# Optimization experiments

Hardware: AMD Instinct MI355X
Metric: run time of the kernel (lower is better)

Reference implementation:

```python
"""Hybrid autoregressive decoder trunk: DEPTH layers of
  x = x + 1/2 * SwiGLU_1(RMSNorm(x))                         (macaron half-step before mixing)
  u = RMSNorm(x); z = u @ W_in   (columns partitioned among pooling, GLA, SSM and the 3 branch gates)
  y_pool = causal multi-scale pooling mixer (4 channel groups, trailing windows 2/4/8/16)
  y_gla  = chunked gated linear attention (4 heads, low-rank forget gate, output gate)
  y_ssm  = S5-style complex-diagonal SSM (groups of 16 channels, 64 complex states each) + GLU
  x = x + (sum_b sigmoid(gate_b(u)) * (y_b @ W_br[b])) @ W_out
  x = x + 1/2 * SwiGLU_2(RMSNorm(x))                         (macaron half-step after mixing)
followed by one final RMSNorm.
Input x: (BATCH, SEQ, D_MODEL) float32; output: (BATCH, SEQ, D_MODEL).
"""
import jax
import jax.numpy as jnp
from jax import lax
import numpy as np

D_MODEL = 2048
BATCH = 4
SEQ = 4096
DEPTH = 2

D_FF = ((8 * D_MODEL // 3 + 255) // 256) * 256
EPS = 1e-6
POOL_WIDTH = D_MODEL // 4
POOL_WINDOWS = (2, 4, 8, 16)
POOL_GROUP = POOL_WIDTH // len(POOL_WINDOWS)
GLA_HEADS = 4
GLA_WIDTH = D_MODEL // 2
GLA_DK = GLA_WIDTH // 2 // GLA_HEADS
GLA_DV = GLA_WIDTH // GLA_HEADS
GLA_GATE_RANK = 16
GLA_TAU = 16.0
GLA_CHUNK = 64
SSM_WIDTH = D_MODEL // 4
SSM_GROUP = 16
SSM_GROUPS = SSM_WIDTH // SSM_GROUP
SSM_STATE = 64
DT_MIN = 1e-3
DT_MAX = 1e-1
N_BRANCH = 3
MIX_WIDTH = POOL_WIDTH + GLA_WIDTH + SSM_WIDTH
IN_SIZES = (POOL_WIDTH, GLA_HEADS * GLA_DK, GLA_HEADS * GLA_DK, GLA_WIDTH, GLA_WIDTH,
            GLA_GATE_RANK, SSM_WIDTH, N_BRANCH * D_MODEL)
IN_WIDTH = sum(IN_SIZES)


def rms_norm(x, g):
    xf = x.astype(jnp.float32)
    y = xf * lax.rsqrt(jnp.mean(xf * xf, axis=-1, keepdims=True) + EPS)
    return (y * g.astype(jnp.float32)).astype(x.dtype)


def swiglu(x, w_gate, w_up, w_down):
    return (jax.nn.silu(x @ w_gate) * (x @ w_up)) @ w_down


def split_columns(z):
    idx = np.cumsum(IN_SIZES)[:-1].tolist()
    return jnp.split(z, idx, axis=-1)


def pool_mixer(x, w_group, scale):
    """x: (B,S,POOL_WIDTH). Per group: trailing mean over window w (cumulative-sum form,
    count excludes positions before the sequence start) minus the token, then a per-group
    linear map and a per-channel scale."""
    B, S, _ = x.shape
    xf = x.astype(jnp.float32).reshape(B, S, len(POOL_WINDOWS), POOL_GROUP)
    csum = jnp.cumsum(xf, axis=1)
    pos = jnp.arange(1, S + 1, dtype=jnp.float32)
    means = []
    for i, w in enumerate(POOL_WINDOWS):
        c = csum[:, :, i]
        lagged = jnp.pad(c, ((0, 0), (w, 0), (0, 0)))[:, :S]
        means.append((c - lagged) / jnp.minimum(pos, float(w))[:, None])
    mean = jnp.stack(means, axis=2)
    mixed = jnp.einsum('bsgc,gcd->bsgd', mean - xf, w_group.astype(jnp.float32))
    return (mixed.reshape(B, S, POOL_WIDTH) * scale.astype(jnp.float32)).astype(x.dtype)


def gla_mixer(q, k, v, r, gate_lr, w_gate2, gate_bias, norm_gain):
    """Chunked gated linear attention. q,k: (B,S,H*dk); v,r: (B,S,H*dv); gate_lr: (B,S,rank).
    S_t = diag(alpha_t) S_{t-1} + k_t^T v_t, o_t = q_t S_t, alpha_t = sigmoid(.)^(1/tau)."""
    B, S, _ = q.shape
    H, C = GLA_HEADS, GLA_CHUNK
    N = S // C
    f32 = jnp.float32
    log_a = jax.nn.log_sigmoid((gate_lr @ w_gate2 + gate_bias).astype(f32)) / GLA_TAU

    def chunks(t, d):
        return t.reshape(B, N, C, H, d).transpose(0, 3, 1, 2, 4)

    qc = chunks(q.astype(f32), GLA_DK) * (GLA_DK ** -0.5)
    kc = chunks(k.astype(f32), GLA_DK)
    vc = chunks(v.astype(f32), GLA_DV)
    bc = jnp.cumsum(chunks(log_a, GLA_DK), axis=3)
    b_last = bc[:, :, :, C - 1:C, :]
    b_mid = bc[:, :, :, C // 2 - 1:C // 2, :]
    causal = jnp.tril(jnp.ones((C, C), dtype=bool))
    scores = jnp.einsum('bhnid,bhnjd->bhnij', qc * jnp.exp(bc - b_mid), kc * jnp.exp(b_mid - bc))
    scores = jnp.where(causal, scores, 0.0)
    o_intra = jnp.einsum('bhnij,bhnjv->bhniv', scores, vc)
    q_dec = qc * jnp.exp(bc)
    kv = jnp.einsum('bhncd,bhncv->nbhdv', kc * jnp.exp(b_last - bc), vc)
    chunk_decay = jnp.exp(b_last[:, :, :, 0, :]).transpose(2, 0, 1, 3)

    def step(state, inp):
        dec, kv_n = inp
        return dec[..., None] * state + kv_n, state

    _, states = lax.scan(step, jnp.zeros((B, H, GLA_DK, GLA_DV), f32), (chunk_decay, kv))
    o_inter = jnp.einsum('bhncd,nbhdv->bhncv', q_dec, states)
    o = (o_intra + o_inter).transpose(0, 2, 3, 1, 4).reshape(B, S, H, GLA_DV)
    o = o * lax.rsqrt(jnp.mean(o * o, axis=-1, keepdims=True) + EPS)
    o = o.reshape(B, S, GLA_WIDTH) * norm_gain.astype(f32)
    return (o * jax.nn.silu(r.astype(f32))).astype(q.dtype)


def s5_mixer(x, a_re, a_im, log_dt, b_re, b_im, c_re, c_im, d, w_glu):
    """x: (B,S,SSM_WIDTH). Each group of 16 channels drives one 64-dim complex-diagonal state
    (MIMO). ZOH: A_bar = exp(dt*A), B_bar = (A_bar - 1)/A * B. y = Re(C h) + D x, then GLU."""
    B, S, _ = x.shape
    f32 = jnp.float32
    a_re, a_im = a_re.astype(f32), a_im.astype(f32)
    b_re, b_im = b_re.astype(f32), b_im.astype(f32)
    xf = x.astype(f32)
    xg = xf.reshape(B, S, SSM_GROUPS, SSM_GROUP)
    dt = jnp.exp(log_dt.astype(f32))[:, None]
    mag = jnp.exp(dt * a_re)
    ab_re = mag * jnp.cos(dt * a_im)
    ab_im = mag * jnp.sin(dt * a_im)
    den = a_re * a_re + a_im * a_im
    f_re = ((ab_re - 1.0) * a_re + ab_im * a_im) / den
    f_im = (ab_im * a_re - (ab_re - 1.0) * a_im) / den
    bb_re = f_re[..., None] * b_re - f_im[..., None] * b_im
    bb_im = f_re[..., None] * b_im + f_im[..., None] * b_re
    u_re = jnp.einsum('bsgh,gph->bsgp', xg, bb_re)
    u_im = jnp.einsum('bsgh,gph->bsgp', xg, bb_im)

    def combine(e1, e2):
        a1r, a1i, h1r, h1i = e1
        a2r, a2i, h2r, h2i = e2
        return (a2r * a1r - a2i * a1i, a2r * a1i + a2i * a1r,
                a2r * h1r - a2i * h1i + h2r, a2r * h1i + a2i * h1r + h2i)

    def scan_one(ur, ui):
        ar = jnp.broadcast_to(ab_re, ur.shape)
        ai = jnp.broadcast_to(ab_im, ur.shape)
        _, _, hr, hi = lax.associative_scan(combine, (ar, ai, ur, ui), axis=0)
        return hr, hi

    h_re, h_im = jax.vmap(scan_one)(u_re, u_im)
    y = (jnp.einsum('bsgp,ghp->bsgh', h_re, c_re.astype(f32))
         - jnp.einsum('bsgp,ghp->bsgh', h_im, c_im.astype(f32)))
    y = y.reshape(B, S, SSM_WIDTH) + d.astype(f32) * xf
    y = jax.nn.gelu(y)
    y = y * jax.nn.sigmoid(y @ w_glu.astype(f32))
    return y.astype(x.dtype)


def _normal(key, shape, std):
    return jax.random.normal(key, shape, jnp.float32) * std


def setup_inputs(seed: int = 0) -> dict:
    key = jax.random.key(seed)
    k = jax.random.split(key, 32)
    L, D, F = DEPTH, D_MODEL, D_FF
    G, P, HG = SSM_GROUPS, SSM_STATE, SSM_GROUP
    nq = len(POOL_WINDOWS)
    a_im = jnp.pi * jnp.arange(P, dtype=jnp.float32)
    return {
        'x': _normal(k[0], (BATCH, SEQ, D), 1.0),
        'ffn1_norm': 1.0 + _normal(k[1], (L, D), 0.02),
        'ffn1_w_gate': _normal(k[2], (L, D, F), D ** -0.5),
        'ffn1_w_up': _normal(k[3], (L, D, F), D ** -0.5),
        'ffn1_w_down': _normal(k[4], (L, F, D), F ** -0.5),
        'mix_norm': 1.0 + _normal(k[5], (L, D), 0.02),
        'w_in': _normal(k[6], (L, D, IN_WIDTH), D ** -0.5),
        'pool_w': _normal(k[7], (L, nq, POOL_GROUP, POOL_GROUP), POOL_GROUP ** -0.5),
        'pool_scale': 1.0 + _normal(k[8], (L, POOL_WIDTH), 0.1),
        'gla_w_gate2': _normal(k[9], (L, GLA_GATE_RANK, GLA_HEADS * GLA_DK), GLA_GATE_RANK ** -0.5),
        'gla_gate_bias': _normal(k[10], (L, GLA_HEADS * GLA_DK), 0.01),
        'gla_norm': 1.0 + _normal(k[11], (L, GLA_WIDTH), 0.02),
        'ssm_a_re': -0.5 + _normal(k[12], (L, G, P), 0.01),
        'ssm_a_im': a_im + _normal(k[13], (L, G, P), 0.01),
        'ssm_log_dt': jax.random.uniform(k[14], (L, G), jnp.float32,
                                         float(np.log(DT_MIN)), float(np.log(DT_MAX))),
        'ssm_b_re': _normal(k[15], (L, G, P, HG), (2 * HG) ** -0.5),
        'ssm_b_im': _normal(k[16], (L, G, P, HG), (2 * HG) ** -0.5),
        'ssm_c_re': _normal(k[17], (L, G, HG, P), (2 * P) ** -0.5),
        'ssm_c_im': _normal(k[18], (L, G, HG, P), (2 * P) ** -0.5),
        'ssm_d': _normal(k[19], (L, SSM_WIDTH), 1.0),
        'ssm_w_glu': _normal(k[20], (L, SSM_WIDTH, SSM_WIDTH), SSM_WIDTH ** -0.5),
        'w_branch': _normal(k[21], (L, MIX_WIDTH, D), (MIX_WIDTH // 2) ** -0.5),
        'w_out': _normal(k[22], (L, D, D), D ** -0.5),
        'ffn2_norm': 1.0 + _normal(k[23], (L, D), 0.02),
        'ffn2_w_gate': _normal(k[24], (L, D, F), D ** -0.5),
        'ffn2_w_up': _normal(k[25], (L, D, F), D ** -0.5),
        'ffn2_w_down': _normal(k[26], (L, F, D), F ** -0.5),
        'final_norm': 1.0 + _normal(k[27], (D,), 0.02),
    }


def reference(x, ffn1_norm, ffn1_w_gate, ffn1_w_up, ffn1_w_down, mix_norm, w_in,
              pool_w, pool_scale, gla_w_gate2, gla_gate_bias, gla_norm,
              ssm_a_re, ssm_a_im, ssm_log_dt, ssm_b_re, ssm_b_im, ssm_c_re, ssm_c_im,
              ssm_d, ssm_w_glu, w_branch, w_out,
              ffn2_norm, ffn2_w_gate, ffn2_w_up, ffn2_w_down, final_norm):
    B, S, D = x.shape
    p0, p1 = POOL_WIDTH, POOL_WIDTH + GLA_WIDTH
    for l in range(DEPTH):
        x = x + 0.5 * swiglu(rms_norm(x, ffn1_norm[l]), ffn1_w_gate[l], ffn1_w_up[l], ffn1_w_down[l])
        u = rms_norm(x, mix_norm[l])
        z = u @ w_in[l]
        p_in, q, k, v, r, g_lr, s_in, gate_logits = split_columns(z)
        y_pool = pool_mixer(p_in, pool_w[l], pool_scale[l])
        y_gla = gla_mixer(q, k, v, r, g_lr, gla_w_gate2[l], gla_gate_bias[l], gla_norm[l])
        y_ssm = s5_mixer(s_in, ssm_a_re[l], ssm_a_im[l], ssm_log_dt[l], ssm_b_re[l], ssm_b_im[l],
                         ssm_c_re[l], ssm_c_im[l], ssm_d[l], ssm_w_glu[l])
        gates = jax.nn.sigmoid(gate_logits.astype(jnp.float32)).astype(x.dtype).reshape(B, S, N_BRANCH, D)
        wb = w_branch[l]
        merged = (gates[:, :, 0] * (y_pool @ wb[:p0])
                  + gates[:, :, 1] * (y_gla @ wb[p0:p1])
                  + gates[:, :, 2] * (y_ssm @ wb[p1:]))
        x = x + merged @ w_out[l]
        x = x + 0.5 * swiglu(rms_norm(x, ffn2_norm[l]), ffn2_w_gate[l], ffn2_w_up[l], ffn2_w_down[l])
    return rms_norm(x, final_norm)
```

## Files before the change

### kernel.hip

```cpp
#include <hip/hip_runtime.h>
#include <hip/hip_cooperative_groups.h>
#include <cstdio>
#include <cstdint>
namespace cg = cooperative_groups;

#ifndef MK_MULTI_LAUNCH
#define MK_MULTI_LAUNCH 0
#endif

#define LAS __attribute__((address_space(3)))
typedef unsigned short bf16_t;
typedef short bf16x8 __attribute__((ext_vector_type(8)));
typedef float f32x4 __attribute__((ext_vector_type(4)));
typedef unsigned u32x4 __attribute__((ext_vector_type(4)));
typedef unsigned u32x2 __attribute__((ext_vector_type(2)));

constexpr int T = 16384, DM = 2048, FF = 5632, SEQ = 4096;
constexpr int ZW = 10240;
constexpr int ZC_POOL = 0, ZC_Q = 512, ZC_K = 1024, ZC_V = 1536, ZC_R = 2560, ZC_S = 3584, ZC_G = 4096;
constexpr int YC_GLA = 512, YC_SSM = 1536;
constexpr int INW = 10256;
constexpr float EPS = 1e-6f;

constexpr size_t MiB = 1u << 20;
constexpr size_t WS_RSS = 0;
constexpr size_t WS_BAR = 917504;
constexpr size_t WS_WGT = 1 * MiB;
constexpr size_t WS_L64 = 1 * MiB + 131072;
constexpr size_t WS_GLR = 2 * MiB;
constexpr size_t WS_DEC = 3 * MiB;
constexpr size_t WS_KT = 4 * MiB;
constexpr size_t WS_E = 5 * MiB;
constexpr size_t WS_HC = 9 * MiB;
constexpr size_t WS_MET = 11 * MiB;
constexpr size_t WS_MCT = 19 * MiB;
constexpr size_t WS_YS = 27 * MiB;
constexpr size_t WS_W1U = 43 * MiB, WS_W1D = 87 * MiB, WS_WIN = 109 * MiB, WS_WBR = 149 * MiB, WS_WO = 157 * MiB, WS_WGLU = 165 * MiB;
constexpr size_t WS_W2U = 166 * MiB, WS_W2D = 210 * MiB;
constexpr size_t WS_XB = 232 * MiB, WS_Y = 296 * MiB, WS_MB = 360 * MiB, WS_KV = 424 * MiB, WS_Z = 488 * MiB, WS_END = 808 * MiB;

constexpr int LDS_BYTES = 147456;

typedef __bf16 bf16v2_t __attribute__((ext_vector_type(2)));
typedef float f32v2_t __attribute__((ext_vector_type(2)));
__device__ __forceinline__ unsigned pk2(float lo, float hi) { const f32v2_t v = {lo, hi}; const bf16v2_t b = __builtin_convertvector(v, bf16v2_t); return __builtin_bit_cast(unsigned, b); }
__device__ __forceinline__ unsigned f2bf(float f) { return pk2(f, 0.f) & 0xffffu; }
__device__ __forceinline__ float bf2f(unsigned short b) { return __uint_as_float(((unsigned)b) << 16); }
__device__ __forceinline__ float bflo(unsigned w) { return __uint_as_float(w << 16); }
__device__ __forceinline__ float bfhi(unsigned w) { return __uint_as_float(w & 0xffff0000u); }
__device__ __forceinline__ float wave_sum(float v) {
#pragma unroll
    for (int o = 1; o < 64; o <<= 1) v += __shfl_xor(v, o);
    return v;
}
__device__ __forceinline__ float sigmoid_f(float x) { return __builtin_amdgcn_rcpf(1.f + __expf(-x)); }
__device__ __forceinline__ float gelu_tanh_f(float x) {
    const float u = 0.7978845608028654f * (x + 0.044715f * x * x * x);
    const float t = 1.f - 2.f * __builtin_amdgcn_rcpf(1.f + __expf(2.f * u));
    return 0.5f * x * (1.f + t);
}
#define LDS_WAIT() asm volatile("s_waitcnt lgkmcnt(0)" ::: "memory")
__device__ __forceinline__ int otid() { int t = threadIdx.x; asm volatile("" : "+v"(t)); return t; }
__device__ __forceinline__ f32x4 mfma16(bf16x8 a, bf16x8 b, f32x4 c) { return __builtin_amdgcn_mfma_f32_16x16x32_bf16(a, b, c, 0, 0, 0); }

namespace pg8 {
constexpr int BM = 256, BK = 64, HALF = 128, HTB = HALF * BK * 2, STAGE_BYTES = 8 * HTB, NXCD = 8, WGM = 8;
__host__ __device__ __forceinline__ int lds_byte(int r, int c) { const int st = (r >> 4) * 2 + (c >> 5), rr = r & 15, cc = c & 31, ob = rr * 64 + cc * 2; return st * 1024 + (ob ^ (((ob >> 9) & 1) << 5)); }
__host__ __device__ __forceinline__ void stage_rc(int b, int& R, int& C) { const int st = b / 1024, sb = b % 1024, swz = sb ^ (((sb >> 9) & 1) << 5); R = (st >> 1) * 16 + swz / 64; C = (st & 1) * 32 + (swz % 64) / 2; }
__host__ __device__ __forceinline__ int perm32(int rho) { const int n = rho >> 4, i = rho & 15; return 8 * (i >> 2) + 4 * n + (i & 3); }

struct Unit { int pm, pn, seg; };
struct Gemm { const bf16_t* A; const bf16_t* Bt; int M, N, K, lda, ldb; };
// ... 100 lines not shown
#undef PG8_STAGE
#undef PG8_LDA
#undef PG8_LDB
#undef PG8_MMA
#undef PG8_WAIT_V
#undef PG8_WAIT_L
#undef PG8_BAR
#undef PG8_SCHED
}

typedef const f32x4 (&AccRef)[2][2][4][2];

struct EpiFfnUp {
    bf16_t* H; const unsigned long long* rss;
    __device__ __forceinline__ void operator()(AccRef acc, const Unit& u, int wr, int wc, int fr, int fq) const {
        const int row0 = u.pm * BM + wr * 64 + fr, col0 = u.pn * 128 + wc * 32 + 8 * fq;
#pragma unroll
        for (int ai = 0; ai < 2; ++ai)
#pragma unroll
            for (int m = 0; m < 4; ++m) {
                const int row = row0 + ai * HALF + m * 16;
                const float rinv = rsqrtf((float)rss[row] * (1.f / (16777216.f * DM)) + EPS);
                float h[8];
#pragma unroll
                for (int n = 0; n < 2; ++n)
#pragma unroll
                    for (int j = 0; j < 4; ++j) { const float gg = acc[ai][0][m][n][j] * rinv, uu = acc[ai][1][m][n][j] * rinv; h[n * 4 + j] = gg * uu * sigmoid_f(gg); }
                u32x4 o; o.x = pk2(h[0], h[1]); o.y = pk2(h[2], h[3]); o.z = pk2(h[4], h[5]); o.w = pk2(h[6], h[7]);
                *(u32x4*)(H + (size_t)row * FF + col0) = o;
            }
    }
};
struct EpiWin {
    bf16_t* Z; const unsigned long long* rss;
    __device__ __forceinline__ void operator()(AccRef acc, const Unit& u, int wr, int wc, int fr, int fq) const {
        const int row0 = u.pm * BM + wr * 64 + fr, col0 = u.pn * BM + wc * 32 + 8 * fq;
        const bool sg = u.pn >= 16;
#pragma unroll
        for (int ai = 0; ai < 2; ++ai)
#pragma unroll
            for (int m = 0; m < 4; ++m) {
                const int row = row0 + ai * HALF + m * 16;
                const float rinv = rsqrtf((float)rss[row] * (1.f / (16777216.f * DM)) + EPS);
#pragma unroll
                for (int bj = 0; bj < 2; ++bj) {
                    float h[8];
#pragma unroll
                    for (int n = 0; n < 2; ++n)
#pragma unroll
                        for (int j = 0; j < 4; ++j) { const float v = acc[ai][bj][m][n][j] * rinv; h[n * 4 + j] = sg ? sigmoid_f(v) : v; }
                    u32x4 o; o.x = pk2(h[0], h[1]); o.y = pk2(h[2], h[3]); o.z = pk2(h[4], h[5]); o.w = pk2(h[6], h[7]);
                    *(u32x4*)(Z + (size_t)row * ZW + col0 + bj * HALF) = o;
                }
            }
    }
};
struct EpiResid {
    const float* xin; float* xout; bf16_t* XB; unsigned long long* rssn; float scale;
    __device__ __forceinline__ void operator()(AccRef acc, const Unit& u, int wr, int wc, int fr, int fq) const {
        const int row0 = u.pm * BM + wr * 64 + fr, col0 = u.pn * BM + wc * 32 + 8 * fq;
#pragma unroll
        for (int ai = 0; ai < 2; ++ai)
#pragma unroll
            for (int m = 0; m < 4; ++m) {
                const int row = row0 + ai * HALF + m * 16;
                float ss = 0.f;
#pragma unroll
                for (int bj = 0; bj < 2; ++bj) {
                    const size_t off = (size_t)row * DM + col0 + bj * HALF;
                    f32x4 x0 = *(const f32x4*)(xin + off), x1 = *(const f32x4*)(xin + off + 4);
                    x0 = x0 + acc[ai][bj][m][0] * scale; x1 = x1 + acc[ai][bj][m][1] * scale;
                    *(f32x4*)(xout + off) = x0; *(f32x4*)(xout + off + 4) = x1;
                    u32x4 o; o.x = pk2(x0[0], x0[1]); o.y = pk2(x0[2], x0[3]); o.z = pk2(x1[0], x1[1]); o.w = pk2(x1[2], x1[3]);
                    *(u32x4*)(XB + off) = o;
                    ss += x0[0] * x0[0] + x0[1] * x0[1] + x0[2] * x0[2] + x0[3] * x0[3] + x1[0] * x1[0] + x1[1] * x1[1] + x1[2] * x1[2] + x1[3] * x1[3];
                }
                ss += __shfl_xor(ss, 16); ss += __shfl_xor(ss, 32);
                if (fq == 0) atomicAdd(rssn + row, (unsigned long long)(ss * 16777216.f));
            }
    }
};
struct EpiBranch {
    const bf16_t* G0; bf16_t* MB;
    __device__ __forceinline__ void operator()(AccRef acc, const Unit& u, int wr, int wc, int fr, int fq) const {
        const int row0 = u.pm * BM + wr * 64 + fr, col0 = u.pn * BM + wc * 32 + 8 * fq;
// ... 280 lines not shown
        float z = bias;
#pragma unroll
        for (int r = 0; r < 16; ++r) z += GL[j * 16 + r] * w[r];
        const float la = (fminf(z, 0.f) - __logf(1.f + __expf(-fabsf(z)))) * (1.f / 16.f);
        run += la; BC[j * 128 + d] = run;
    }
    TOT[jq * 128 + d] = run;
    __syncthreads();
    float off = 0.f;
    for (int q = 0; q < jq; ++q) off += TOT[q * 128 + d];
    if (jq > 0) {
#pragma unroll 4
        for (int jj = 0; jj < 16; ++jj) BC[(jq * 16 + jj) * 128 + d] += off;
    }
    __syncthreads();
}

__device__ __forceinline__ int tsw(int x, int j) { return x * PV + ((((j >> 3) ^ ((x >> 3) & 7)) << 3) | (j & 7)); }
__device__ __forceinline__ int tsc(int x, int c) { return x * PV + ((c ^ ((x >> 3) & 7)) << 3); }
__device__ __forceinline__ float bfe(const u32x4& v, int e) { const unsigned w = (e < 2) ? v.x : (e < 4) ? v.y : (e < 6) ? v.z : v.w; return (e & 1) ? bfhi(w) : bflo(w); }
__device__ __forceinline__ unsigned short bfr(const u32x4& v, int e) { const unsigned w = (e < 2) ? v.x : (e < 4) ? v.y : (e < 6) ? v.z : v.w; return (unsigned short)((e & 1) ? (w >> 16) : (w & 0xffffu)); }

__device__ __forceinline__ void gla_kv_unit(const Args& a, int l, unsigned char* lds, int unit) {
    const int tid = otid(), lane = tid & 63, wave = tid >> 6, r16 = lane & 15, quad = lane >> 4;
    const int bh = unit >> 6, n = unit & 63, b = bh >> 2, h = bh & 3, t0 = b * SEQ + n * 64;
    const bf16_t* Z = (const bf16_t*)(a.ws + WS_Z); bf16_t* KV = (bf16_t*)(a.ws + WS_KV); float* DEC = (float*)(a.ws + WS_DEC);
    u32x4 kreg[2], vreg[4];
#pragma unroll
    for (int i = 0; i < 2; ++i) { const int p = tid + 512 * i; kreg[i] = *(const u32x4*)(Z + (size_t)(t0 + (p >> 4)) * ZW + ZC_K + h * 128 + (p & 15) * 8); }
#pragma unroll
    for (int i = 0; i < 4; ++i) { const int p = tid + 512 * i; vreg[i] = *(const u32x4*)(Z + (size_t)(t0 + (p >> 5)) * ZW + ZC_V + h * 256 + (p & 31) * 8); }
    gla_bc(a, l, lds, t0, h);
    const float* BC = (const float*)(lds + OFF_BC); bf16_t* KTl = (bf16_t*)(lds + OFF_QP); bf16_t* VT = (bf16_t*)(lds + OFF_VT);
#pragma unroll
    for (int i = 0; i < 2; ++i) {
        const int p = tid + 512 * i, j = p >> 4, d0 = (p & 15) * 8;
        const f32x4 bl0 = *(const f32x4*)(BC + 63 * 128 + d0), bl1 = *(const f32x4*)(BC + 63 * 128 + d0 + 4);
        const f32x4 bc0 = *(const f32x4*)(BC + j * 128 + d0), bc1 = *(const f32x4*)(BC + j * 128 + d0 + 4);
#pragma unroll
        for (int e = 0; e < 8; ++e) { const float bl = e < 4 ? bl0[e & 3] : bl1[e & 3], bc = e < 4 ? bc0[e & 3] : bc1[e & 3];
            KTl[tsw(d0 + e, j)] = (bf16_t)f2bf(bfe(kreg[i], e) * __expf(bl - bc)); }
    }
    if (tid < 128) DEC[(size_t)unit * 128 + tid] = __expf(BC[63 * 128 + tid]);
#pragma unroll
    for (int i = 0; i < 4; ++i) {
        const int p = tid + 512 * i, j = p >> 5, v0 = (p & 31) * 8;
#pragma unroll
        for (int e = 0; e < 8; ++e) VT[tsw(v0 + e, j)] = bfr(vreg[i], e);
    }
    __syncthreads();
    f32x4 acc[8][2];
#pragma unroll
    for (int i = 0; i < 8; ++i) { acc[i][0] = (f32x4){0.f, 0.f, 0.f, 0.f}; acc[i][1] = (f32x4){0.f, 0.f, 0.f, 0.f}; }
#pragma unroll
    for (int kb = 0; kb < 2; ++kb) {
        bf16x8 bf[2];
#pragma unroll
        for (int v2 = 0; v2 < 2; ++v2) bf[v2] = *(const bf16x8*)(VT + tsc((wave * 2 + v2) * 16 + r16, kb * 4 + quad));
#pragma unroll
        for (int db = 0; db < 8; ++db) { const bf16x8 af = *(const bf16x8*)(KTl + tsc(db * 16 + r16, kb * 4 + quad));
            acc[db][0] = mfma16(af, bf[0], acc[db][0]); acc[db][1] = mfma16(af, bf[1], acc[db][1]); }
    }
#pragma unroll
    for (int db = 0; db < 8; ++db)
#pragma unroll
        for (int v2 = 0; v2 < 2; ++v2) { const int v = (wave * 2 + v2) * 16 + r16; u32x2 o; o.x = pk2(acc[db][v2][0], acc[db][v2][1]); o.y = pk2(acc[db][v2][2], acc[db][v2][3]);
            *(u32x2*)(KV + ((size_t)unit * 256 + v) * 128 + db * 16 + quad * 4) = o; }
    __syncthreads();
}

__device__ __forceinline__ void gla_scan(const Args& a, int G) {
    bf16_t* KV = (bf16_t*)(a.ws + WS_KV); const float* DEC = (const float*)(a.ws + WS_DEC);
    for (int id = blockIdx.x * 512 + otid(); id < 16 * 256 * 32; id += G * 512) {
        const int bh = id >> 13, v = (id >> 5) & 255, d0 = (id & 31) * 4;
        float s0 = 0.f, s1 = 0.f, s2 = 0.f, s3 = 0.f;
#pragma unroll 8
        for (int n = 0; n < 64; ++n) {
            const int unit = bh * 64 + n;
            u32x2* p = (u32x2*)(KV + ((size_t)unit * 256 + v) * 128 + d0);
            const u32x2 kv = *p; const f32x4 dc = *(const f32x4*)(DEC + (size_t)unit * 128 + d0);
            u32x2 o; o.x = pk2(s0, s1); o.y = pk2(s2, s3); *p = o;
            s0 = dc[0] * s0 + bflo(kv.x); s1 = dc[1] * s1 + bfhi(kv.x); s2 = dc[2] * s2 + bflo(kv.y); s3 = dc[3] * s3 + bfhi(kv.y);
        }
    }
}

__device__ __forceinline__ void gla_out_unit(const Args& a, int l, unsigned char* lds, int unit) {
    const int tid = otid(), lane = tid & 63, wave = tid >> 6, r16 = lane & 15, quad = lane >> 4;
    const int bh = unit >> 6, n = unit & 63, b = bh >> 2, h = bh & 3, t0 = b * SEQ + n * 64;
    const bf16_t* Z = (const bf16_t*)(a.ws + WS_Z); const bf16_t* KV = (const bf16_t*)(a.ws + WS_KV); bf16_t* Y = (bf16_t*)(a.ws + WS_Y);
    u32x4 qreg[2], kreg[2], vreg[4];
#pragma unroll
    for (int i = 0; i < 2; ++i) { const int p = tid + 512 * i; const bf16_t* rp = Z + (size_t)(t0 + (p >> 4)) * ZW + h * 128 + (p & 15) * 8;
        qreg[i] = *(const u32x4*)(rp + ZC_Q); kreg[i] = *(const u32x4*)(rp + ZC_K); }
#pragma unroll
    for (int i = 0; i < 4; ++i) { const int p = tid + 512 * i; vreg[i] = *(const u32x4*)(Z + (size_t)(t0 + (p >> 5)) * ZW + ZC_V + h * 256 + (p & 31) * 8); }
    gla_bc(a, l, lds, t0, h);
    const float* BC = (const float*)(lds + OFF_BC);
    bf16_t* QP = (bf16_t*)(lds + OFF_QP); bf16_t* KP = (bf16_t*)(lds + OFF_KP); bf16_t* QD = (bf16_t*)(lds + OFF_QD); bf16_t* VT = (bf16_t*)(lds + OFF_VT); bf16_t* PB = (bf16_t*)(lds + OFF_PB);
    float* OB = (float*)(lds + OFF_OB);
#pragma unroll
    for (int i = 0; i < 2; ++i) {
        const int p = tid + 512 * i, j = p >> 4, d0 = (p & 15) * 8;
        const f32x4 bm0 = *(const f32x4*)(BC + 31 * 128 + d0), bm1 = *(const f32x4*)(BC + 31 * 128 + d0 + 4);
        const f32x4 bc0 = *(const f32x4*)(BC + j * 128 + d0), bc1 = *(const f32x4*)(BC + j * 128 + d0 + 4);
        float qp[8], kp[8], qd[8];
#pragma unroll
        for (int e = 0; e < 8; ++e) { const float bm = e < 4 ? bm0[e & 3] : bm1[e & 3], bc = e < 4 ? bc0[e & 3] : bc1[e & 3];
            const float qv = bfe(qreg[i], e) * 0.08838834764831845f, kv = bfe(kreg[i], e);
            qp[e] = qv * __expf(bc - bm); kp[e] = kv * __expf(bm - bc); qd[e] = qv * __expf(bc); }
        u32x4 o; o.x = pk2(qp[0], qp[1]); o.y = pk2(qp[2], qp[3]); o.z = pk2(qp[4], qp[5]); o.w = pk2(qp[6], qp[7]); *(u32x4*)(QP + j * PQ + d0) = o;
        o.x = pk2(kp[0], kp[1]); o.y = pk2(kp[2], kp[3]); o.z = pk2(kp[4], kp[5]); o.w = pk2(kp[6], kp[7]); *(u32x4*)(KP + j * PQ + d0) = o;
        o.x = pk2(qd[0], qd[1]); o.y = pk2(qd[2], qd[3]); o.z = pk2(qd[4], qd[5]); o.w = pk2(qd[6], qd[7]); *(u32x4*)(QD + j * PQ + d0) = o;
    }
#pragma unroll
    for (int i = 0; i < 4; ++i) {
        const int p = tid + 512 * i, j = p >> 5, v0 = (p & 31) * 8;
#pragma unroll
        for (int e = 0; e < 8; ++e) VT[tsw(v0 + e, j)] = bfr(vreg[i], e);
    }
    bf16x8 bfk[4][2];
#pragma unroll
    for (int kb = 0; kb < 4; ++kb)
#pragma unroll
        for (int v2 = 0; v2 < 2; ++v2) bfk[kb][v2] = *(const bf16x8*)(KV + ((size_t)unit * 256 + (wave * 2 + v2) * 16 + r16) * 128 + kb * 32 + quad * 8);
    u32x2 rv8[8];
#pragma unroll
    for (int rr = 0; rr < 8; ++rr) rv8[rr] = *(const u32x2*)(Z + (size_t)(t0 + wave * 8 + rr) * ZW + ZC_R + h * 256 + lane * 4);
    __syncthreads();
    {
        const int ib = wave >> 1;
#pragma unroll
        for (int jbi = 0; jbi < 2; ++jbi) {
            const int jb = (wave & 1) * 2 + jbi;
            f32x4 sc = (f32x4){0.f, 0.f, 0.f, 0.f};
            if (jb <= ib) {
#pragma unroll
                for (int kb = 0; kb < 4; ++kb) sc = mfma16(*(const bf16x8*)(QP + (ib * 16 + r16) * PQ + kb * 32 + quad * 8), *(const bf16x8*)(KP + (jb * 16 + r16) * PQ + kb * 32 + quad * 8), sc);
// ... 20 lines not shown
#pragma unroll
        for (int ib = 0; ib < 4; ++ib) { const bf16x8 af = *(const bf16x8*)(QD + (ib * 16 + r16) * PQ + kb * 32 + quad * 8);
            acc[ib][0] = mfma16(af, bfk[kb][0], acc[ib][0]); acc[ib][1] = mfma16(af, bfk[kb][1], acc[ib][1]); }
    }
#pragma unroll
    for (int ib = 0; ib < 4; ++ib)
#pragma unroll
        for (int v2 = 0; v2 < 2; ++v2)
#pragma unroll
            for (int i = 0; i < 4; ++i) OB[(ib * 16 + quad * 4 + i) * POB + (wave * 2 + v2) * 16 + r16] = acc[ib][v2][i];
    __syncthreads();
    {
        const float* gn = a.in[I_GNORM] + (size_t)l * 1024 + h * 256 + lane * 4;
        const f32x4 gain = *(const f32x4*)gn;
#pragma unroll
        for (int rr = 0; rr < 8; ++rr) {
            const int i = wave * 8 + rr;
            const f32x4 v = *(const f32x4*)(OB + i * POB + lane * 4);
            const float ss = wave_sum(v[0] * v[0] + v[1] * v[1] + v[2] * v[2] + v[3] * v[3]);
            const float rinv = rsqrtf(ss * (1.f / 256.f) + EPS);
            const u32x2 rv = rv8[rr];
            const float r0 = bflo(rv.x), r1 = bfhi(rv.x), r2 = bflo(rv.y), r3 = bfhi(rv.y);
            u32x2 o; o.x = pk2(v[0] * rinv * gain[0] * r0 * sigmoid_f(r0), v[1] * rinv * gain[1] * r1 * sigmoid_f(r1));
            o.y = pk2(v[2] * rinv * gain[2] * r2 * sigmoid_f(r2), v[3] * rinv * gain[3] * r3 * sigmoid_f(r3));
            *(u32x2*)(Y + (size_t)(t0 + i) * DM + YC_GLA + h * 256 + lane * 4) = o;
        }
    }
    __syncthreads();
}

__device__ __forceinline__ void ssm_end_unit(const Args& a, int unit) {
    const int tid = otid(), lane = tid & 63, wave = tid >> 6, r16 = lane & 15, quad = lane >> 4;
    const int g = unit >> 2, rb = unit & 3;
    const bf16_t* Z = (const bf16_t*)(a.ws + WS_Z); const bf16_t* MET = (const bf16_t*)(a.ws + WS_MET); float* E = (float*)(a.ws + WS_E);
    const int crow = rb * 64 + (wave & 3) * 16, qg = (wave >> 2) * 64;
    const int ch = (quad & 1) * 8, jo = quad >> 1;
    f32x4 acc[4];
#pragma unroll
    for (int i = 0; i < 4; ++i) acc[i] = (f32x4){0.f, 0.f, 0.f, 0.f};
    const bf16_t* ap = Z + (size_t)((crow + r16) * 64 + jo) * ZW + ZC_S + g * 16 + ch;
    const bf16_t* bp = MET + ((size_t)(g * 128 + qg + r16) * 64 + jo) * 16 + ch;
#pragma unroll 4
    for (int kb = 0; kb < 32; ++kb) {
        const bf16x8 af = *(const bf16x8*)(ap + (size_t)kb * 2 * ZW);
#pragma unroll
        for (int nb = 0; nb < 4; ++nb) acc[nb] = mfma16(af, *(const bf16x8*)(bp + (size_t)nb * 16 * 1024 + kb * 32), acc[nb]);
    }
#pragma unroll
    for (int nb = 0; nb < 4; ++nb)
#pragma unroll
        for (int i = 0; i < 4; ++i) E[((size_t)(crow + quad * 4 + i) * 32 + g) * 128 + qg + nb * 16 + r16] = acc[nb][i];
}
__device__ __forceinline__ void ssm_scan(const Args& a, int id) {
    const int b = id >> 11, g = (id >> 6) & 31, p = id & 63;
    const float* E = (const float*)(a.ws + WS_E); bf16_t* HC = (bf16_t*)(a.ws + WS_HC); const float* L64 = (const float*)(a.ws + WS_L64);
    const float lr = L64[(g * 64 + p) * 2], li = L64[(g * 64 + p) * 2 + 1];
    float hr = 0.f, hi = 0.f;
#pragma unroll 8
    for (int n = 0; n < 64; ++n) {
        const size_t base = ((size_t)(b * 64 + n) * 32 + g) * 128;
        HC[base + p] = (bf16_t)f2bf(hr); HC[base + 64 + p] = (bf16_t)f2bf(hi);
        const float er = E[base + p], ei = E[base + 64 + p];
        const float nr = lr * hr - li * hi + er, ni = lr * hi + li * hr + ei;
        hr = nr; hi = ni;
    }
}
__device__ __forceinline__ void ssm_out_unit(const Args& a, int unit) {
    const int tid = otid(), lane = tid & 63, wave = tid >> 6, r16 = lane & 15, quad = lane >> 4;
    const int g = unit >> 4, cb = unit & 15;
    const bf16_t* Z = (const bf16_t*)(a.ws + WS_Z); const bf16_t* KT = (const bf16_t*)(a.ws + WS_KT); const bf16_t* MCT = (const bf16_t*)(a.ws + WS_MCT);
    const bf16_t* HC = (const bf16_t*)(a.ws + WS_HC); bf16_t* YS = (bf16_t*)(a.ws + WS_YS);
    const int ch = (quad & 1) * 8, jo = quad >> 1;
    f32x4 acc[2][4];
#pragma unroll
    for (int i = 0; i < 2; ++i)
#pragma unroll
        for (int k = 0; k < 4; ++k) acc[i][k] = (f32x4){0.f, 0.f, 0.f, 0.f};
    const int kbn = cb * 2 + 2;
    const bf16x8 zero8 = (bf16x8){0, 0, 0, 0, 0, 0, 0, 0};
    for (int kb0 = 0; kb0 < kbn; kb0 += 2) {
        bf16x8 af[2][2], bf[2][4];
#pragma unroll
        for (int u = 0; u < 2; ++u) {
            const int kb = kb0 + u, jp = kb * 2 + jo; const bool on = kb < kbn;
#pragma unroll
            for (int rk = 0; rk < 2; ++rk) af[u][rk] = on ? *(const bf16x8*)(Z + (size_t)((wave * 32 + rk * 16 + r16) * 64 + jp) * ZW + ZC_S + g * 16 + ch) : zero8;
#pragma unroll
            for (int nb = 0; nb < 4; ++nb) { const int dl = cb * 4 + nb - jp; bf[u][nb] = (on && dl >= 0) ? *(const bf16x8*)(KT + ((size_t)(g * 64 + dl) * 16 + r16) * 16 + ch) : zero8; }
        }
#pragma unroll
        for (int u = 0; u < 2; ++u)
#pragma unroll
            for (int nb = 0; nb < 4; ++nb) { acc[0][nb] = mfma16(af[u][0], bf[u][nb], acc[0][nb]); acc[1][nb] = mfma16(af[u][1], bf[u][nb], acc[1][nb]); }
    }
#pragma unroll
    for (int kb = 0; kb < 4; ++kb) {
        bf16x8 af[2];
#pragma unroll
        for (int rk = 0; rk < 2; ++rk) af[rk] = *(const bf16x8*)(HC + ((size_t)(wave * 32 + rk * 16 + r16) * 32 + g) * 128 + kb * 32 + quad * 8);
#pragma unroll
        for (int nb = 0; nb < 4; ++nb) { const bf16x8 bf = *(const bf16x8*)(MCT + ((size_t)g * 1024 + (cb * 4 + nb) * 16 + r16) * 128 + kb * 32 + quad * 8);
            acc[0][nb] = mfma16(af[0], bf, acc[0][nb]); acc[1][nb] = mfma16(af[1], bf, acc[1][nb]); }
    }
#pragma unroll
    for (int rk = 0; rk < 2; ++rk)
#pragma unroll
        for (int nb = 0; nb < 4; ++nb)
#pragma unroll
            for (int i = 0; i < 4; ++i) { const int chunk = wave * 32 + rk * 16 + quad * 4 + i, t = chunk * 64 + cb * 4 + nb;
                YS[(size_t)t * 512 + g * 16 + r16] = (bf16_t)f2bf(gelu_tanh_f(acc[rk][nb][i])); }
}

__device__ __forceinline__ void phase_final(const Args& a, int G) {
    const int tid = otid(), lane = tid & 63, wave = tid >> 6;
    const int gw = blockIdx.x * 8 + wave, NGW = G * 8;
    const unsigned long long* rss = (const unsigned long long*)(a.ws + WS_RSS) + (size_t)6 * T; const float* gf = a.in[I_FINN];
    for (int row = gw; row < T; row += NGW) {
        const float rinv = rsqrtf((float)rss[row] * (1.f / (16777216.f * DM)) + EPS);
        f32x4* xr = (f32x4*)(a.out + (size_t)row * DM) + lane; const f32x4* gr = (const f32x4*)gf + lane;
#pragma unroll
        for (int i = 0; i < 8; ++i) { f32x4 v = xr[64 * i]; const f32x4 gg = gr[64 * i]; v = v * rinv * gg; xr[64 * i] = v; }
    }
}

// ... 46 lines not shown
            const unsigned og = xb_add(&bar[XB_TOP], 1u);
            const unsigned tg = og / nx;
            if (og + 1u == (tg + 1u) * nx) xb_add(&bar[XB_TOPGEN], 1u);
            else XB_SPIN(xb_ld(&bar[XB_TOPGEN]) == tg, bar);
            __builtin_amdgcn_fence(__ATOMIC_ACQUIRE, "agent");
            xb_add(&bar[XB_XGEN(b.x)], 1u);
            asm volatile("s_waitcnt vmcnt(0)" ::: "memory");
        } else {
            XB_SPIN(xb_ld(&bar[XB_XGEN(b.x)]) == gen, bar);
            __builtin_amdgcn_fence(__ATOMIC_ACQUIRE, "agent");
            asm volatile("s_waitcnt vmcnt(0)" ::: "memory");
        }
    }
    __syncthreads();
}

constexpr int PH_PER_LAYER = 12, N_PHASES = 2 * PH_PER_LAYER + 1;

__global__ void __launch_bounds__(512, 2) mega_fwd(Args a) {
    extern __shared__ __attribute__((aligned(16))) unsigned char lds[];
    cg::grid_group grid = cg::this_grid();
    constexpr int G = 256;
    unsigned char* ws = a.ws;
    LAS unsigned char* ldsl = (LAS unsigned char*)lds;
    unsigned long long* rssb = (unsigned long long*)(ws + WS_RSS);
    volatile LAS unsigned* bst = (volatile LAS unsigned*)(ldsl + (LDS_BYTES - 64));
    if (threadIdx.x < 2) bst[threadIdx.x] = 0u;
    __syncthreads();
    XcdBarrier bar = xcd_barrier_post((unsigned*)(ws + WS_BAR), bst);
#if !MK_MULTI_LAUNCH
    if (a.ph_hi - a.ph_lo > 1) grid.sync();
#endif
    for (int ph = a.ph_lo; ph < a.ph_hi; ++ph) {
        if (ph != a.ph_lo) xcd_barrier(bar);
        if (ph == N_PHASES - 1) { phase_final(a, G); continue; }
        const int l = ph / PH_PER_LAYER, k = ph % PH_PER_LAYER;
#ifdef PROBE_K
        for (int rep = 0; rep < ((k == PROBE_K) ? 2 : 1); ++rep) {
        if (rep) xcd_barrier(bar);
#endif
        if (k == 0) {
#ifndef NO_PREP
            phase_prep(a, l, lds, G);
#endif
        } else if (k == 1 || k == 10) {
            const int second = (k == 10);
            pg8::Gemm g{(const bf16_t*)(ws + WS_XB), (const bf16_t*)(ws + (second ? WS_W2U : WS_W1U)), T, 2 * FF, DM, DM, DM};
            pg8::StaticOrder S; S.init(T, 2 * FF, G, (int)blockIdx.x);
            pg8::EpiFfnUp E{(bf16_t*)(ws + WS_Z), rssb + (size_t)(3 * l + (second ? 2 : 0)) * T};
            pg8::gemm_phase(ldsl, g, S, E);
        } else if (k == 2 || k == 11) {
            const int second = (k == 11);
            pg8::Gemm g{(const bf16_t*)(ws + WS_Z), (const bf16_t*)(ws + (second ? WS_W2D : WS_W1D)), T, DM, FF, FF, FF};
            pg8::StaticOrder S; S.init(T, DM, G, (int)blockIdx.x);
            const float* xin = (l == 0 && !second) ? a.in[I_X] : a.out;
            pg8::EpiResid E{xin, a.out, (bf16_t*)(ws + WS_XB), rssb + (size_t)(3 * l + (second ? 3 : 1)) * T, 0.5f};
            pg8::gemm_phase(ldsl, g, S, E);
        } else if (k == 3) {
            pg8::Gemm g{(const bf16_t*)(ws + WS_XB), (const bf16_t*)(ws + WS_WIN), T, ZW, DM, DM, DM};
            pg8::StaticOrder S; S.init(T, ZW, G, (int)blockIdx.x);
            pg8::EpiWin E{(bf16_t*)(ws + WS_Z), rssb + (size_t)(3 * l + 1) * T};
            pg8::gemm_phase(ldsl, g, S, E);
#ifndef NO_GLR
            phase_glr(a, rssb + (size_t)(3 * l + 1) * T, G);
#endif
        } else if (k == 4) {
#ifndef NO_GLA
            for (int u = blockIdx.x; u < 1024; u += G) gla_kv_unit(a, l, lds, u);
#endif
#ifndef NO_SSM
            for (int u = G - 1 - (int)blockIdx.x; u < 128; u += G) ssm_end_unit(a, u);
#endif
#ifndef NO_POOL
            phase_pool(a, G);
#endif
        } else if (k == 5) {
#ifndef NO_GLA
            gla_scan(a, G);
#endif
#ifndef NO_SSM
            { const int id = (G - 1 - (int)blockIdx.x) * 512 + otid(); if (id < 8192) ssm_scan(a, id); }
#endif
        } else if (k == 6) {
#ifndef NO_GLA
            for (int u = blockIdx.x; u < 1024; u += G) gla_out_unit(a, l, lds, u);
#endif
#ifndef NO_SSM
            for (int u = blockIdx.x; u < 512; u += G) ssm_out_unit(a, u);
#endif
        } else if (k == 7) {
            pg8::Gemm g{(const bf16_t*)(ws + WS_YS), (const bf16_t*)(ws + WS_WGLU), T, 512, 512, 512, 512};
            pg8::StaticOrder S; S.init(T, 512, G, (int)blockIdx.x);
            pg8::EpiGlu E{(const bf16_t*)(ws + WS_YS), (bf16_t*)(ws + WS_Y)};
            pg8::gemm_phase(ldsl, g, S, E);
        } else if (k == 8) {
            const bf16_t* Y = (const bf16_t*)(ws + WS_Y); const bf16_t* Wb = (const bf16_t*)(ws + WS_WBR); const bf16_t* Zg = (const bf16_t*)(ws + WS_Z) + ZC_G;
            pg8::BranchOrder S; S.init(T, DM, G, (int)blockIdx.x);
            pg8::Gemm g{Y, Wb, T, DM, DM, DM, DM}; pg8::EpiBranch E{Zg, (bf16_t*)(ws + WS_MB)};
            pg8::gemm_phase(ldsl, g, S, E);
        } else if (k == 9) {
            pg8::Gemm g{(const bf16_t*)(ws + WS_MB), (const bf16_t*)(ws + WS_WO), T, DM, DM, DM, DM};
            pg8::StaticOrder S; S.init(T, DM, G, (int)blockIdx.x);
            pg8::EpiResid E{a.out, a.out, (bf16_t*)(ws + WS_XB), rssb + (size_t)(3 * l + 2) * T, 1.0f};
            pg8::gemm_phase(ldsl, g, S, E);
        }
#ifdef PROBE_K
        }
#endif
    }
}

extern "C" void kernel_launch(void* const* d_in, const int* in_sizes, int n_in, void* d_out, int out_size, void* d_ws, size_t ws_size, hipStream_t stream) {
    static int grid = 0;
    if (grid == 0) {
        if (n_in != 28 || in_sizes[0] != T * DM || out_size != T * DM || ws_size < WS_END) {
            fprintf(stderr, "kernel_launch: unexpected problem (n_in %d, in0 %d, out %d, ws %zu, need %zu)\n", n_in, n_in > 0 ? in_sizes[0] : -1, out_size, ws_size, (size_t)WS_END);
            grid = -1; return;
        }
        int dev = 0, cus = 0, per_cu = 0;
        hipGetDevice(&dev);
        hipDeviceGetAttribute(&cus, hipDeviceAttributeMultiprocessorCount, dev);
// ... 26 lines not shown
```

Baseline: 7.040 ms.

## Store SSM inputs in group-major layout and cache GLA decay cumsums globally

The W_in GEMM epilogue now writes the SSM input columns into a separate group-major buffer with 16-element rows, so the SSM end and out units read contiguous 32-byte rows instead of stride-ZW gathers. The GLA kv unit stores its per-chunk decay cumulative sums to a global buffer, and the GLA out unit loads them from there instead of recomputing them with gla_bc. The SSM out loop also unrolls over four k-blocks instead of two. Several ifdef-guarded probe loops are added as well. The cost is extra workspace, extra global writes and reads of the decay table, and higher register pressure from the deeper unroll.

```diff
diff --git a/kernel.hip b/kernel.hip
--- a/kernel.hip
+++ b/kernel.hip
@@ -37,7 +37,7 @@
 constexpr size_t WS_YS = 27 * MiB;
 constexpr size_t WS_W1U = 43 * MiB, WS_W1D = 87 * MiB, WS_WIN = 109 * MiB, WS_WBR = 149 * MiB, WS_WO = 157 * MiB, WS_WGLU = 165 * MiB;
 constexpr size_t WS_W2U = 166 * MiB, WS_W2D = 210 * MiB;
-constexpr size_t WS_XB = 232 * MiB, WS_Y = 296 * MiB, WS_MB = 360 * MiB, WS_KV = 424 * MiB, WS_Z = 488 * MiB, WS_END = 808 * MiB;
+constexpr size_t WS_XB = 232 * MiB, WS_Y = 296 * MiB, WS_MB = 360 * MiB, WS_KV = 424 * MiB, WS_Z = 488 * MiB, WS_BCG = 808 * MiB, WS_XS = 840 * MiB, WS_END = 856 * MiB;
 
 constexpr int LDS_BYTES = 147456;
 
@@ -204,10 +204,13 @@
     }
 };
 struct EpiWin {
-    bf16_t* Z; const unsigned long long* rss;
+    bf16_t* Z; const unsigned long long* rss; bf16_t* XS;
     __device__ __forceinline__ void operator()(AccRef acc, const Unit& u, int wr, int wc, int fr, int fq) const {
         const int row0 = u.pm * BM + wr * 64 + fr, col0 = u.pn * BM + wc * 32 + 8 * fq;
         const bool sg = u.pn >= 16;
+        const bool ssm = (u.pn == 14) | (u.pn == 15);
+        const int cs = col0 - ZC_S;
+        bf16_t* const dst = ssm ? XS + (size_t)(cs >> 4) * T * 16 + (cs & 15) : Z + col0; const size_t pitch = ssm ? 16 : ZW; const size_t bjstep = ssm ? (size_t)8 * T * 16 : (size_t)HALF;
 #pragma unroll
         for (int ai = 0; ai < 2; ++ai)
 #pragma unroll
@@ -222,7 +225,7 @@
 #pragma unroll
                         for (int j = 0; j < 4; ++j) { const float v = acc[ai][bj][m][n][j] * rinv; h[n * 4 + j] = sg ? sigmoid_f(v) : v; }
                     u32x4 o; o.x = pk2(h[0], h[1]); o.y = pk2(h[2], h[3]); o.z = pk2(h[4], h[5]); o.w = pk2(h[6], h[7]);
-                    *(u32x4*)(Z + (size_t)row * ZW + col0 + bj * HALF) = o;
+                    *(u32x4*)(dst + (size_t)row * pitch + bj * bjstep) = o;
                 }
             }
     }
@@ -569,6 +572,11 @@
     for (int i = 0; i < 4; ++i) { const int p = tid + 512 * i; vreg[i] = *(const u32x4*)(Z + (size_t)(t0 + (p >> 5)) * ZW + ZC_V + h * 256 + (p & 31) * 8); }
     gla_bc(a, l, lds, t0, h);
     const float* BC = (const float*)(lds + OFF_BC); bf16_t* KTl = (bf16_t*)(lds + OFF_QP); bf16_t* VT = (bf16_t*)(lds + OFF_VT);
+    {
+        float* BCG = (float*)(a.ws + WS_BCG);
+#pragma unroll
+        for (int i = 0; i < 4; ++i) { const int p = tid + 512 * i, j = p >> 5, d0 = (p & 31) * 4; *(f32x4*)(BCG + (size_t)(t0 + j) * 512 + h * 128 + d0) = *(const f32x4*)(BC + j * 128 + d0); }
+    }
 #pragma unroll
     for (int i = 0; i < 2; ++i) {
         const int p = tid + 512 * i, j = p >> 4, d0 = (p & 15) * 8;
@@ -632,15 +640,19 @@
         qreg[i] = *(const u32x4*)(rp + ZC_Q); kreg[i] = *(const u32x4*)(rp + ZC_K); }
 #pragma unroll
     for (int i = 0; i < 4; ++i) { const int p = tid + 512 * i; vreg[i] = *(const u32x4*)(Z + (size_t)(t0 + (p >> 5)) * ZW + ZC_V + h * 256 + (p & 31) * 8); }
-    gla_bc(a, l, lds, t0, h);
-    const float* BC = (const float*)(lds + OFF_BC);
+    const float* BCG = (const float*)(a.ws + WS_BCG);
+    f32x4 bcr[2][2], bmr[2][2];
+#pragma unroll
+    for (int i = 0; i < 2; ++i) { const int p = tid + 512 * i, j = p >> 4, d0 = (p & 15) * 8;
+        bcr[i][0] = *(const f32x4*)(BCG + (size_t)(t0 + j) * 512 + h * 128 + d0); bcr[i][1] = *(const f32x4*)(BCG + (size_t)(t0 + j) * 512 + h * 128 + d0 + 4);
+        bmr[i][0] = *(const f32x4*)(BCG + (size_t)(t0 + 31) * 512 + h * 128 + d0); bmr[i][1] = *(const f32x4*)(BCG + (size_t)(t0 + 31) * 512 + h * 128 + d0 + 4); }
     bf16_t* QP = (bf16_t*)(lds + OFF_QP); bf16_t* KP = (bf16_t*)(lds + OFF_KP); bf16_t* QD = (bf16_t*)(lds + OFF_QD); bf16_t* VT = (bf16_t*)(lds + OFF_VT); bf16_t* PB = (bf16_t*)(lds + OFF_PB);
     float* OB = (float*)(lds + OFF_OB);
 #pragma unroll
     for (int i = 0; i < 2; ++i) {
         const int p = tid + 512 * i, j = p >> 4, d0 = (p & 15) * 8;
-        const f32x4 bm0 = *(const f32x4*)(BC + 31 * 128 + d0), bm1 = *(const f32x4*)(BC + 31 * 128 + d0 + 4);
-        const f32x4 bc0 = *(const f32x4*)(BC + j * 128 + d0), bc1 = *(const f32x4*)(BC + j * 128 + d0 + 4);
+        const f32x4 bm0 = bmr[i][0], bm1 = bmr[i][1];
+        const f32x4 bc0 = bcr[i][0], bc1 = bcr[i][1];
         float qp[8], kp[8], qd[8];
 #pragma unroll
         for (int e = 0; e < 8; ++e) { const float bm = e < 4 ? bm0[e & 3] : bm1[e & 3], bc = e < 4 ? bc0[e & 3] : bc1[e & 3];
@@ -727,17 +739,17 @@
 __device__ __forceinline__ void ssm_end_unit(const Args& a, int unit) {
     const int tid = otid(), lane = tid & 63, wave = tid >> 6, r16 = lane & 15, quad = lane >> 4;
     const int g = unit >> 2, rb = unit & 3;
-    const bf16_t* Z = (const bf16_t*)(a.ws + WS_Z); const bf16_t* MET = (const bf16_t*)(a.ws + WS_MET); float* E = (float*)(a.ws + WS_E);
+    const bf16_t* XS = (const bf16_t*)(a.ws + WS_XS); const bf16_t* MET = (const bf16_t*)(a.ws + WS_MET); float* E = (float*)(a.ws + WS_E);
     const int crow = rb * 64 + (wave & 3) * 16, qg = (wave >> 2) * 64;
     const int ch = (quad & 1) * 8, jo = quad >> 1;
     f32x4 acc[4];
 #pragma unroll
     for (int i = 0; i < 4; ++i) acc[i] = (f32x4){0.f, 0.f, 0.f, 0.f};
-    const bf16_t* ap = Z + (size_t)((crow + r16) * 64 + jo) * ZW + ZC_S + g * 16 + ch;
+    const bf16_t* ap = XS + ((size_t)g * T + (crow + r16) * 64 + jo) * 16 + ch;
     const bf16_t* bp = MET + ((size_t)(g * 128 + qg + r16) * 64 + jo) * 16 + ch;
 #pragma unroll 4
     for (int kb = 0; kb < 32; ++kb) {
-        const bf16x8 af = *(const bf16x8*)(ap + (size_t)kb * 2 * ZW);
+        const bf16x8 af = *(const bf16x8*)(ap + (size_t)kb * 2 * 16);
 #pragma unroll
         for (int nb = 0; nb < 4; ++nb) acc[nb] = mfma16(af, *(const bf16x8*)(bp + (size_t)nb * 16 * 1024 + kb * 32), acc[nb]);
     }
@@ -763,7 +775,7 @@
 __device__ __forceinline__ void ssm_out_unit(const Args& a, int unit) {
     const int tid = otid(), lane = tid & 63, wave = tid >> 6, r16 = lane & 15, quad = lane >> 4;
     const int g = unit >> 4, cb = unit & 15;
-    const bf16_t* Z = (const bf16_t*)(a.ws + WS_Z); const bf16_t* KT = (const bf16_t*)(a.ws + WS_KT); const bf16_t* MCT = (const bf16_t*)(a.ws + WS_MCT);
+    const bf16_t* XS = (const bf16_t*)(a.ws + WS_XS); const bf16_t* KT = (const bf16_t*)(a.ws + WS_KT); const bf16_t* MCT = (const bf16_t*)(a.ws + WS_MCT);
     const bf16_t* HC = (const bf16_t*)(a.ws + WS_HC); bf16_t* YS = (bf16_t*)(a.ws + WS_YS);
     const int ch = (quad & 1) * 8, jo = quad >> 1;
     f32x4 acc[2][4];
@@ -773,18 +785,18 @@
         for (int k = 0; k < 4; ++k) acc[i][k] = (f32x4){0.f, 0.f, 0.f, 0.f};
     const int kbn = cb * 2 + 2;
     const bf16x8 zero8 = (bf16x8){0, 0, 0, 0, 0, 0, 0, 0};
-    for (int kb0 = 0; kb0 < kbn; kb0 += 2) {
-        bf16x8 af[2][2], bf[2][4];
-#pragma unroll
-        for (int u = 0; u < 2; ++u) {
+    for (int kb0 = 0; kb0 < kbn; kb0 += 4) {
+        bf16x8 af[4][2], bf[4][4];
+#pragma unroll
+        for (int u = 0; u < 4; ++u) {
             const int kb = kb0 + u, jp = kb * 2 + jo; const bool on = kb < kbn;
 #pragma unroll
-            for (int rk = 0; rk < 2; ++rk) af[u][rk] = on ? *(const bf16x8*)(Z + (size_t)((wave * 32 + rk * 16 + r16) * 64 + jp) * ZW + ZC_S + g * 16 + ch) : zero8;
+            for (int rk = 0; rk < 2; ++rk) af[u][rk] = on ? *(const bf16x8*)(XS + ((size_t)g * T + (wave * 32 + rk * 16 + r16) * 64 + jp) * 16 + ch) : zero8;
 #pragma unroll
             for (int nb = 0; nb < 4; ++nb) { const int dl = cb * 4 + nb - jp; bf[u][nb] = (on && dl >= 0) ? *(const bf16x8*)(KT + ((size_t)(g * 64 + dl) * 16 + r16) * 16 + ch) : zero8; }
         }
 #pragma unroll
-        for (int u = 0; u < 2; ++u)
+        for (int u = 0; u < 4; ++u)
 #pragma unroll
             for (int nb = 0; nb < 4; ++nb) { acc[0][nb] = mfma16(af[u][0], bf[u][nb], acc[0][nb]); acc[1][nb] = mfma16(af[u][1], bf[u][nb], acc[1][nb]); }
     }
@@ -897,7 +909,12 @@
     if (a.ph_hi - a.ph_lo > 1) grid.sync();
 #endif
     for (int ph = a.ph_lo; ph < a.ph_hi; ++ph) {
-        if (ph != a.ph_lo) xcd_barrier(bar);
+        if (ph != a.ph_lo) {
+            xcd_barrier(bar);
+#ifdef PROBE_SYNC
+            for (int q = 0; q < 4; ++q) xcd_barrier(bar);
+#endif
+        }
         if (ph == N_PHASES - 1) { phase_final(a, G); continue; }
         const int l = ph / PH_PER_LAYER, k = ph % PH_PER_LAYER;
 #ifdef PROBE_K
@@ -924,7 +941,7 @@
         } else if (k == 3) {
             pg8::Gemm g{(const bf16_t*)(ws + WS_XB), (const bf16_t*)(ws + WS_WIN), T, ZW, DM, DM, DM};
             pg8::StaticOrder S; S.init(T, ZW, G, (int)blockIdx.x);
-            pg8::EpiWin E{(bf16_t*)(ws + WS_Z), rssb + (size_t)(3 * l + 1) * T};
+            pg8::EpiWin E{(bf16_t*)(ws + WS_Z), rssb + (size_t)(3 * l + 1) * T, (bf16_t*)(ws + WS_XS)};
             pg8::gemm_phase(ldsl, g, S, E);
 #ifndef NO_GLR
             phase_glr(a, rssb + (size_t)(3 * l + 1) * T, G);
@@ -932,6 +949,9 @@
         } else if (k == 4) {
 #ifndef NO_GLA
             for (int u = blockIdx.x; u < 1024; u += G) gla_kv_unit(a, l, lds, u);
+#ifdef PROBE_GLA1
+            for (int u = blockIdx.x; u < 1024; u += G) gla_kv_unit(a, l, lds, u);
+#endif
 #endif
 #ifndef NO_SSM
             for (int u = G - 1 - (int)blockIdx.x; u < 128; u += G) ssm_end_unit(a, u);
@@ -949,9 +969,15 @@
         } else if (k == 6) {
 #ifndef NO_GLA
             for (int u = blockIdx.x; u < 1024; u += G) gla_out_unit(a, l, lds, u);
+#ifdef PROBE_GLA3
+            for (int u = blockIdx.x; u < 1024; u += G) gla_out_unit(a, l, lds, u);
+#endif
 #endif
 #ifndef NO_SSM
             for (int u = blockIdx.x; u < 512; u += G) ssm_out_unit(a, u);
+#ifdef PROBE_SSM3
+            for (int u = blockIdx.x; u < 512; u += G) ssm_out_unit(a, u);
+#endif
 #endif
         } else if (k == 7) {
             pg8::Gemm g{(const bf16_t*)(ws + WS_YS), (const bf16_t*)(ws + WS_WGLU), T, 512, 512, 512, 512};
```

Result: no change. 7.019 ms (-0.3%).
